# Kernel tuning notes

Hardware: AMD Instinct MI355X
Metric: run time of the kernel (lower is better)

## Reference

```python
"""Hybrid diffusion / flow-matching backbone: DEPTH layers with parallel head groups.

Each layer applies an adaLN-modulated RMSNorm, then ONE combined input projection whose
columns are split among three token mixers running side by side on the same normalised input:
  A) differential attention (6 heads, 2-D axial rotary),
  B) chunked spatial-gating MLP (gMLP style, 4 channel groups, 128-position chunks, bidirectional),
  C) multi-head latent attention (6 heads, low-rank q / kv compression, decoupled 2-D rotary key).
Head-group outputs are concatenated and sent through ONE output projection, gated residual add,
then an adaLN-modulated RMSNorm + squared-ReLU MLP, gated residual add.
Context tokens are an un-noised prefix through the same weights, modulated by c_ctx; they read
only context, latent tokens read context + latent in one softmax. Final RMSNorm on the latent stream.

Inputs: x (BATCH, SEQ, D_MODEL), c (BATCH, D_MODEL), ctx (BATCH, CTX_LEN, D_MODEL), c_ctx (D_MODEL,),
plus per-layer parameters stacked on a leading DEPTH axis.
Output: (BATCH, SEQ, D_MODEL) latent stream.
"""
import math
import jax, jax.numpy as jnp
from jax import lax
import numpy as np

D_MODEL = 2048
BATCH = 4
SEQ = 2048
DEPTH = 2

CTX_LEN = 256
GRID_W = 64
Q_BLOCK = 128
EPS = 1e-6
ROPE_THETA = 10000.0

DA_HEADS = 6
DA_QK_DIM = 64
DA_V_DIM = 2 * DA_QK_DIM
DA_WIDTH = DA_HEADS * DA_V_DIM
DA_QK_COLS = DA_HEADS * 2 * DA_QK_DIM
DA_SCALE = DA_QK_DIM ** -0.5

GM_GROUPS = 4
GM_CH = 128
GM_CHUNK = 128
GM_WIDTH = GM_GROUPS * GM_CH

MLA_HEADS = 6
MLA_Q_RANK = 512
MLA_KV_RANK = 512
MLA_NOPE = 128
MLA_ROPE = 64
MLA_V = 128
MLA_WIDTH = MLA_HEADS * MLA_V
MLA_SCALE = (MLA_NOPE + MLA_ROPE) ** -0.5

ROT_DIM = 64
MIX_WIDTH = DA_WIDTH + GM_WIDTH + MLA_WIDTH
IN_SIZES = (DA_QK_COLS, DA_QK_COLS, DA_WIDTH, GM_WIDTH, GM_WIDTH, MLA_Q_RANK, MLA_KV_RANK, MLA_ROPE)
IN_COLS = sum(IN_SIZES)
D_FF = 4 * D_MODEL


def rms_norm(x, g):
    xf = x.astype(jnp.float32)
    y = xf * lax.rsqrt(jnp.mean(xf * xf, axis=-1, keepdims=True) + EPS)
    return (y * g.astype(jnp.float32)).astype(x.dtype)


def modulate(h, shift, scale):
    return h * (1.0 + scale) + shift


def axial_rope_tables(rows):
    row = jnp.repeat(jnp.arange(rows, dtype=jnp.float32), GRID_W)
    col = jnp.tile(jnp.arange(GRID_W, dtype=jnp.float32), rows)
    n_f = ROT_DIM // 4
    inv = ROPE_THETA ** (-jnp.arange(n_f, dtype=jnp.float32) / n_f)
    ang = jnp.concatenate([row[:, None] * inv, col[:, None] * inv], axis=-1)
    return jnp.cos(ang), jnp.sin(ang)


def apply_rope(x, cos, sin):
    extra = x.ndim - 3
    cs = cos.reshape(cos.shape[:1] + (1,) * extra + cos.shape[1:]).astype(x.dtype)
    sn = sin.reshape(sin.shape[:1] + (1,) * extra + sin.shape[1:]).astype(x.dtype)
    xp = x.reshape(x.shape[:-1] + (x.shape[-1] // 2, 2))
    x0, x1 = xp[..., 0], xp[..., 1]
    return jnp.stack([x0 * cs - x1 * sn, x0 * sn + x1 * cs], axis=-1).reshape(x.shape)


def split_in(z):
    offs = [int(o) for o in np.cumsum(IN_SIZES)[:-1]]
    return jnp.split(z, offs, axis=-1)


def over_query_blocks(fn, *qs):
    b, n = qs[0].shape[:2]
    nb = n // Q_BLOCK
    blocks = tuple(jnp.moveaxis(q.reshape((b, nb, Q_BLOCK) + q.shape[2:]), 1, 0) for q in qs)
    out = lax.map(lambda blk: fn(*blk), blocks)
    out = jnp.moveaxis(out, 0, 1)
    return out.reshape((b, n) + out.shape[3:])


def diff_attention(q, k, v, lam, scale):
    s = jnp.einsum('bqhcd,bkhcd->bhcqk', q, k).astype(jnp.float32) * scale
    p = jax.nn.softmax(s, axis=-1)
    w = p[:, :, 0] - lam * p[:, :, 1]
    return jnp.einsum('bhqk,bkhd->bqhd', w.astype(v.dtype), v)


def mla_attention(q_nope, q_rope, k_nope, k_rope, v, scale):
    s = (jnp.einsum('bqhd,bkhd->bhqk', q_nope, k_nope)
         + jnp.einsum('bqhr,bkr->bhqk', q_rope, k_rope)).astype(jnp.float32) * scale
    p = jax.nn.softmax(s, axis=-1).astype(v.dtype)
    return jnp.einsum('bhqk,bkhd->bqhd', p, v)


def chunk_spatial_gating(u, v, w_spatial, b_spatial):
    b, n = u.shape[:2]
    vb = v.reshape(b, n // GM_CHUNK, GM_CHUNK, GM_GROUPS, GM_CH)
    mixed = jnp.einsum('gpq,bmqgc->bmpgc', w_spatial, vb) + b_spatial.T[None, None, :, :, None]
    return (u * mixed.reshape(b, n, GM_GROUPS, GM_CH)).reshape(b, n, GM_WIDTH)


def keys_values(z, g_mla_kv, w_mla_ukv, rope):
    b, n, _ = z.shape
    _, k, v, _, _, _, ckv, kr = split_in(z)
    k = k.reshape(b, n, DA_HEADS, 2, DA_QK_DIM)
    v = v.reshape(b, n, DA_HEADS, DA_V_DIM)
    kv = (rms_norm(ckv, g_mla_kv) @ w_mla_ukv).reshape(b, n, MLA_HEADS, MLA_NOPE + MLA_V)
    k_nope, v_mla = kv[..., :MLA_NOPE], kv[..., MLA_NOPE:]
    if rope is not None:
        cos, sin = rope
        k = apply_rope(k, cos, sin)
        kr = apply_rope(kr, cos, sin)
    return k, v, k_nope, kr, v_mla


def queries_and_gating(z, g_gm_v, w_spatial, b_spatial, g_mla_q, w_mla_uq, rope):
    b, n, _ = z.shape
    q, _, _, gu, gv, cq, _, _ = split_in(z)
    q = q.reshape(b, n, DA_HEADS, 2, DA_QK_DIM)
    qm = (rms_norm(cq, g_mla_q) @ w_mla_uq).reshape(b, n, MLA_HEADS, MLA_NOPE + MLA_ROPE)
    q_nope, q_rope = qm[..., :MLA_NOPE], qm[..., MLA_NOPE:]
    if rope is not None:
        cos, sin = rope
        q = apply_rope(q, cos, sin)
        q_rope = apply_rope(q_rope, cos, sin)
    u = jax.nn.gelu(gu, approximate=False).reshape(b, n, GM_GROUPS, GM_CH)
    v = rms_norm(jax.nn.gelu(gv, approximate=False).reshape(b, n, GM_GROUPS, GM_CH), g_gm_v)
    gated = chunk_spatial_gating(u, v, w_spatial, b_spatial)
    return q, q_nope, q_rope, gated


def diff_head_out(o, g_da_sub, lam_init):
    b, n = o.shape[:2]
    return (rms_norm(o, g_da_sub) * (1.0 - lam_init)).reshape(b, n, DA_WIDTH)


def sq_relu_mlp(h, w_fc1, w_fc2):
    return jnp.square(jax.nn.relu(h @ w_fc1)) @ w_fc2


def setup_inputs(seed: int = 0) -> dict:
    key = jax.random.key(seed)
    ks = jax.random.split(key, 25)
    f32 = jnp.float32

    def nrm(k, shape, scale):
        return jax.random.normal(k, shape, f32) * scale

    def gain(k, shape):
        return 1.0 + 0.02 * jax.random.normal(k, shape, f32)

    return {
        'x': nrm(ks[0], (BATCH, SEQ, D_MODEL), 1.0),
        'c': nrm(ks[1], (BATCH, D_MODEL), 1.0),
        'ctx': nrm(ks[2], (BATCH, CTX_LEN, D_MODEL), 1.0),
        'c_ctx': nrm(ks[3], (D_MODEL,), 1.0),
        'w_mod': nrm(ks[4], (DEPTH, D_MODEL, 6 * D_MODEL), 0.5 * D_MODEL ** -0.5),
        'b_mod': nrm(ks[5], (DEPTH, 6 * D_MODEL), 0.01),
        'g_norm_mix': gain(ks[6], (DEPTH, D_MODEL)),
        'g_norm_mlp': gain(ks[7], (DEPTH, D_MODEL)),
        'w_in': nrm(ks[8], (DEPTH, D_MODEL, IN_COLS), D_MODEL ** -0.5),
        'lam_q1': nrm(ks[9], (DEPTH, DA_QK_DIM), 0.1),
        'lam_k1': nrm(ks[10], (DEPTH, DA_QK_DIM), 0.1),
        'lam_q2': nrm(ks[11], (DEPTH, DA_QK_DIM), 0.1),
        'lam_k2': nrm(ks[12], (DEPTH, DA_QK_DIM), 0.1),
        'g_da_sub': gain(ks[13], (DEPTH, DA_V_DIM)),
        'g_gm_v': gain(ks[14], (DEPTH, GM_GROUPS, GM_CH)),
        'w_spatial': nrm(ks[15], (DEPTH, GM_GROUPS, GM_CHUNK, GM_CHUNK), GM_CHUNK ** -0.5),
        'b_spatial': gain(ks[16], (DEPTH, GM_GROUPS, GM_CHUNK)),
        'g_mla_q': gain(ks[17], (DEPTH, MLA_Q_RANK)),
        'w_mla_uq': nrm(ks[18], (DEPTH, MLA_Q_RANK, MLA_HEADS * (MLA_NOPE + MLA_ROPE)), MLA_Q_RANK ** -0.5),
        'g_mla_kv': gain(ks[19], (DEPTH, MLA_KV_RANK)),
        'w_mla_ukv': nrm(ks[20], (DEPTH, MLA_KV_RANK, MLA_HEADS * (MLA_NOPE + MLA_V)), MLA_KV_RANK ** -0.5),
        'w_out': nrm(ks[21], (DEPTH, MIX_WIDTH, D_MODEL), MIX_WIDTH ** -0.5),
        'w_fc1': nrm(ks[22], (DEPTH, D_MODEL, D_FF), D_MODEL ** -0.5),
        'w_fc2': nrm(ks[23], (DEPTH, D_FF, D_MODEL), D_FF ** -0.5),
        'g_final': gain(ks[24], (D_MODEL,)),
    }


def reference(x, c, ctx, c_ctx, w_mod, b_mod, g_norm_mix, g_norm_mlp, w_in,
              lam_q1, lam_k1, lam_q2, lam_k2, g_da_sub, g_gm_v, w_spatial, b_spatial,
              g_mla_q, w_mla_uq, g_mla_kv, w_mla_ukv, w_out, w_fc1, w_fc2, g_final):
    n = x.shape[1]
    rows = n // GRID_W
    rope = axial_rope_tables(rows)
    xc = ctx
    sc_lat = jax.nn.silu(c)
    sc_ctx = jax.nn.silu(c_ctx)

    for l in range(DEPTH):
        update_ctx = l < DEPTH - 1
        lam_init = 0.8 - 0.6 * math.exp(-0.3 * l)
        f32 = jnp.float32
        lam = (jnp.exp(jnp.sum(lam_q1[l].astype(f32) * lam_k1[l].astype(f32)))
               - jnp.exp(jnp.sum(lam_q2[l].astype(f32) * lam_k2[l].astype(f32))) + lam_init)

        mod = sc_lat @ w_mod[l] + b_mod[l]
        mod_c = sc_ctx @ w_mod[l] + b_mod[l]
        sh1, sc1, gt1, sh2, sc2, gt2 = jnp.split(mod[:, None, :], 6, axis=-1)
        csh1, csc1, cgt1, csh2, csc2, cgt2 = jnp.split(mod_c, 6, axis=-1)

        h = modulate(rms_norm(x, g_norm_mix[l]), sh1, sc1)
        hc = modulate(rms_norm(xc, g_norm_mix[l]), csh1, csc1)
        z = h @ w_in[l]
        zc = hc @ w_in[l]

        k, v, kn, kr, vm = keys_values(z, g_mla_kv[l], w_mla_ukv[l], rope)
        kc, vc, knc, krc, vmc = keys_values(zc, g_mla_kv[l], w_mla_ukv[l], None)
        q, qn, qr, gated = queries_and_gating(z, g_gm_v[l], w_spatial[l], b_spatial[l],
                                              g_mla_q[l], w_mla_uq[l], rope)

        k_all = jnp.concatenate([kc, k], axis=1)
        v_all = jnp.concatenate([vc, v], axis=1)
        kn_all = jnp.concatenate([knc, kn], axis=1)
        kr_all = jnp.concatenate([krc, kr], axis=1)
        vm_all = jnp.concatenate([vmc, vm], axis=1)
        o_da = over_query_blocks(lambda qb: diff_attention(qb, k_all, v_all, lam, DA_SCALE), q)
        o_mla = over_query_blocks(
            lambda qnb, qrb: mla_attention(qnb, qrb, kn_all, kr_all, vm_all, MLA_SCALE), qn, qr)
        heads = jnp.concatenate([diff_head_out(o_da, g_da_sub[l], lam_init), gated,
                                 o_mla.reshape(o_mla.shape[0], n, MLA_WIDTH)], axis=-1)
        x = x + gt1 * (heads @ w_out[l])

        h2 = modulate(rms_norm(x, g_norm_mlp[l]), sh2, sc2)
        x = x + gt2 * sq_relu_mlp(h2, w_fc1[l], w_fc2[l])

        if update_ctx:
            qc, qnc, qrc, gated_c = queries_and_gating(zc, g_gm_v[l], w_spatial[l], b_spatial[l],
                                                       g_mla_q[l], w_mla_uq[l], None)
            o_da_c = diff_attention(qc, kc, vc, lam, DA_SCALE)
            o_mla_c = mla_attention(qnc, qrc, knc, krc, vmc, MLA_SCALE)
            heads_c = jnp.concatenate([diff_head_out(o_da_c, g_da_sub[l], lam_init), gated_c,
                                       o_mla_c.reshape(o_mla_c.shape[0], CTX_LEN, MLA_WIDTH)], axis=-1)
            xc = xc + cgt1 * (heads_c @ w_out[l])
            h2c = modulate(rms_norm(xc, g_norm_mlp[l]), csh2, csc2)
            xc = xc + cgt2 * sq_relu_mlp(h2c, w_fc1[l], w_fc2[l])

    return rms_norm(x, g_final)
```

## Files before the change

kernel.hip:

```cpp
#include <hip/hip_runtime.h>
#include <hip/hip_cooperative_groups.h>
#include <cstdio>
#include <cstdint>
namespace cg = cooperative_groups;
namespace pg8 {
#define PG8_LAS __attribute__((address_space(3)))
typedef unsigned short bf16_t;
typedef short bf16x8 __attribute__((ext_vector_type(8)));
typedef float f32x4 __attribute__((ext_vector_type(4)));
typedef unsigned u32x4 __attribute__((ext_vector_type(4)));
constexpr int BM = 256, BK = 64, HALF = 128, HTB = HALF * BK * 2  , STAGE_BYTES = 8 * HTB, NXCD = 8, WGM = 8;

__host__ __device__ __forceinline__ int lds_byte(int r, int c) { const int st = (r >> 4) * 2 + (c >> 5), rr = r & 15, cc = c & 31, ob = rr * 64 + cc * 2; return st * 1024 + (ob ^ (((ob >> 9) & 1) << 5)); }
__host__ __device__ __forceinline__ void stage_rc(int b, int& R, int& C) { const int st = b / 1024, sb = b % 1024, swz = sb ^ (((sb >> 9) & 1) << 5); R = (st >> 1) * 16 + swz / 64; C = (st & 1) * 32 + (swz % 64) / 2; }
__host__ __device__ __forceinline__ int perm32(int rho) { const int n = rho >> 4, i = rho & 15; return 8 * (i >> 2) + 4 * n + (i & 3); }

struct Unit { int pm, pn, k0, ks; };
struct Gemm { const bf16_t* A; const bf16_t* Bt; int M, N, K, ld; };

__device__ __forceinline__ unsigned cvt_pk_bf16(float lo, float hi) { unsigned r; asm volatile("v_cvt_pk_bf16_f32 %0, %1, %2" : "=v"(r) : "v"(lo), "v"(hi)); return r; }
typedef float f32x2 __attribute__((ext_vector_type(2)));
__device__ __forceinline__ f32x2 gelu_pk(f32x2 v) {
    const f32x2 av = __builtin_elementwise_abs(v), d = av * 0.2316418882f + 1.0f;
    f32x2 t; t.x = __builtin_amdgcn_rcpf(d.x); t.y = __builtin_amdgcn_rcpf(d.y);
// ... 595 lines not shown
        } else {
            XB_SPIN(xb_ld(&bar[XB_XGEN(b.x)]) == gen, bar);
            __builtin_amdgcn_fence(__ATOMIC_ACQUIRE, "agent");
            asm volatile("s_waitcnt vmcnt(0)" ::: "memory");
        }
    }
    __syncthreads();
}

namespace att {
#define SBAR() __builtin_amdgcn_sched_barrier(0)
constexpr int V_TILE = 64 * 128 * 2, K_OFF = 2 * V_TILE, K_TILE_MAX = 64 * 192 * 2, WS_OFF = K_OFF + 2 * K_TILE_MAX;
constexpr int QR_OFF = WS_OFF + 2048;
constexpr float THR = 6.0f;
__device__ __forceinline__ int crow(int r, int hi) { return (r & 3) + 8 * (r >> 2) + 4 * hi; }
__device__ __forceinline__ int v_st(int k, int c) { const int kk = (k & ~0xC) | ((k & 4) << 1) | ((k & 8) >> 1); return ((kk >> 3) * 4 + (c >> 5)) * 512 + ((kk & 7) * 32 + (c & 31)) * 2; }
__device__ __forceinline__ int v_rd_base(int lane) { return ((lane & 3) << 3) | (((lane >> 2) & 3) << 6) | (((lane >> 4) & 1) << 5) | (((lane >> 5) & 1) << 8); }
constexpr int v_rd_off(int d0, int ks, int half) { return d0 * 512 + ks * 4096 + half * 2048; }
template <int OFF> __device__ __forceinline__ s16x4 tr_read(int vb) { s16x4 r; asm volatile("ds_read_b64_tr_b16 %0, %1 offset:%2" : "=&v"(r) : "v"(vb), "i"(OFF) : "memory"); return r; }
template <int D0> __device__ __forceinline__ void pv_one(f32x16& od, int vb, bf16x8 pa0, bf16x8 pa1, bf16x8 pa2, bf16x8 pa3) {
    const s16x4 l0 = tr_read<v_rd_off(D0, 0, 0)>(vb), h0 = tr_read<v_rd_off(D0, 0, 1)>(vb), l1 = tr_read<v_rd_off(D0, 1, 0)>(vb), h1 = tr_read<v_rd_off(D0, 1, 1)>(vb);
    const s16x4 l2 = tr_read<v_rd_off(D0, 2, 0)>(vb), h2 = tr_read<v_rd_off(D0, 2, 1)>(vb), l3 = tr_read<v_rd_off(D0, 3, 0)>(vb), h3 = tr_read<v_rd_off(D0, 3, 1)>(vb);
    asm volatile("s_waitcnt lgkmcnt(0)" ::: "memory"); SBAR();
#define PK(L, H) (bf16x8){L[0], L[1], L[2], L[3], H[0], H[1], H[2], H[3]}
    od = __builtin_amdgcn_mfma_f32_32x32x16_bf16(pa0, PK(l0, h0), od, 0, 0, 0);
    od = __builtin_amdgcn_mfma_f32_32x32x16_bf16(pa1, PK(l1, h1), od, 0, 0, 0);
    od = __builtin_amdgcn_mfma_f32_32x32x16_bf16(pa2, PK(l2, h2), od, 0, 0, 0);
    od = __builtin_amdgcn_mfma_f32_32x32x16_bf16(pa3, PK(l3, h3), od, 0, 0, 0);
#undef PK
}

template <int KS> __device__ __forceinline__ void v_read8(int vb, s16x4 (&L)[4], s16x4 (&H)[4]) {
    L[0] = tr_read<v_rd_off(0, KS, 0)>(vb); H[0] = tr_read<v_rd_off(0, KS, 1)>(vb); L[1] = tr_read<v_rd_off(1, KS, 0)>(vb); H[1] = tr_read<v_rd_off(1, KS, 1)>(vb);
    L[2] = tr_read<v_rd_off(2, KS, 0)>(vb); H[2] = tr_read<v_rd_off(2, KS, 1)>(vb); L[3] = tr_read<v_rd_off(3, KS, 0)>(vb); H[3] = tr_read<v_rd_off(3, KS, 1)>(vb);
}
#define PKV(L, H) (bf16x8){L[0], L[1], L[2], L[3], H[0], H[1], H[2], H[3]}
__device__ __forceinline__ void pv_mma4(f32x16 (&o)[4], bf16x8 pa, const s16x4 (&L)[4], const s16x4 (&H)[4]) {
    o[0] = __builtin_amdgcn_mfma_f32_32x32x16_bf16(pa, PKV(L[0], H[0]), o[0], 0, 0, 0);
    o[1] = __builtin_amdgcn_mfma_f32_32x32x16_bf16(pa, PKV(L[1], H[1]), o[1], 0, 0, 0);
    o[2] = __builtin_amdgcn_mfma_f32_32x32x16_bf16(pa, PKV(L[2], H[2]), o[2], 0, 0, 0);
    o[3] = __builtin_amdgcn_mfma_f32_32x32x16_bf16(pa, PKV(L[3], H[3]), o[3], 0, 0, 0);
}
__device__ __forceinline__ void pv_all(f32x16 (&o)[4], int vb, bf16x8 pa0, bf16x8 pa1, bf16x8 pa2, bf16x8 pa3) {
    s16x4 LA[4], HA[4], LB[4], HB[4];
    v_read8<0>(vb, LA, HA); v_read8<1>(vb, LB, HB);
    asm volatile("s_waitcnt lgkmcnt(8)" ::: "memory"); SBAR(); pv_mma4(o, pa0, LA, HA); SBAR();
    v_read8<2>(vb, LA, HA);
    asm volatile("s_waitcnt lgkmcnt(8)" ::: "memory"); SBAR(); pv_mma4(o, pa1, LB, HB); SBAR();
    v_read8<3>(vb, LB, HB);
    asm volatile("s_waitcnt lgkmcnt(8)" ::: "memory"); SBAR(); pv_mma4(o, pa2, LA, HA); SBAR();
    asm volatile("s_waitcnt lgkmcnt(0)" ::: "memory"); SBAR(); pv_mma4(o, pa3, LB, HB);
}
#undef PKV
template <int DQK> __device__ __forceinline__ int k_off(int r, int c) { return r * (DQK * 2) + ((c ^ ((r >> 1) & 7)) << 4); }

template <int DQK>
__device__ __forceinline__ void attn_pass(f32x16 (&o)[4], const bf16* __restrict__ Qw, int ldq, const bf16* __restrict__ Kb, int ldk, const bf16* __restrict__ Vb, int ldv, int NT, LAS unsigned char* lds) {
    constexpr int KT = 64 * DQK * 2, NKC = DQK / 8, NKS = (64 * NKC) / NTHR, ND = DQK / 16;
    int tid_ = threadIdx.x; asm volatile("" : "+v"(tid_)); const int tid = tid_, wid = tid >> 6, lane = tid & 63, r32 = lane & 31, hi = lane >> 5;
    LAS unsigned char* V_lds = lds; LAS unsigned char* K_lds = lds + K_OFF;
    LAS float* wsf = (LAS float*)(lds + WS_OFF) + wid * 64;
    constexpr int NDR = ND < 8 ? ND : 8;
    bf16x8 qr[NDR];
#pragma unroll
    for (int d0 = 0; d0 < NDR; ++d0) qr[d0] = *(const bf16x8*)(Qw + (size_t)r32 * ldq + d0 * 16 + hi * 8);
    LAS unsigned char* qpark = lds + QR_OFF + wid * 4096 + lane * 16;
#pragma unroll
    for (int d0 = NDR; d0 < ND; ++d0) *(LAS bf16x8*)(qpark + (d0 - NDR) * 1024) = *(const bf16x8*)(Qw + (size_t)r32 * ldq + d0 * 16 + hi * 8);
    unsigned kgo[NKS]; int klo[NKS];
#pragma unroll
    for (int i = 0; i < NKS; ++i) { const int idx = tid + NTHR * i, r = idx / NKC, c = idx - r * NKC; kgo[i] = (unsigned)(r * ldk + c * 8) * 2u; klo[i] = k_off<DQK>(r, c); }
    const int sr = tid >> 4, sc = (tid & 15) * 8, vst0 = v_st(sr, sc), vst1 = v_st(32 + sr, sc);
    const unsigned vgo0 = (unsigned)(sr * ldv + sc) * 2u, vgo1 = (unsigned)((32 + sr) * ldv + sc) * 2u;
    const int vb0 = (int)(uintptr_t)V_lds + v_rd_base(lane);
    bf16x8 ksA[NKS], vsA0, vsA1, ksB[NKS], vsB0, vsB1;
#define SLOAD(S, k0) do { const char* kt_ = (const char*)(Kb + (size_t)(k0) * ldk); const char* vt_ = (const char*)(Vb + (size_t)(k0) * ldv); \
        _Pragma("unroll") for (int i_ = 0; i_ < NKS; ++i_) ks##S[i_] = *(const bf16x8*)(kt_ + kgo[i_]); \
        vs##S##0 = *(const bf16x8*)(vt_ + vgo0); vs##S##1 = *(const bf16x8*)(vt_ + vgo1); } while (0)
#define SWRITE(S, buf) do { _Pragma("unroll") for (int i_ = 0; i_ < NKS; ++i_) *(LAS bf16x8*)(K_lds + (buf) * KT + klo[i_]) = ks##S[i_]; \
        *(LAS bf16x8*)(V_lds + (buf) * V_TILE + vst0) = vs##S##0; *(LAS bf16x8*)(V_lds + (buf) * V_TILE + vst1) = vs##S##1; } while (0)
    float m_reg = -1e30f, l_reg = 0.f;
#pragma unroll
    for (int d = 0; d < 4; ++d) o[d] = f32x16{};
#define TILE(buf) do { \
        f32x16 p0 = f32x16{}, p1 = f32x16{}; \
        { const LAS unsigned char* Kt = K_lds + (buf) * KT; \
          _Pragma("unroll") for (int d0 = 0; d0 < ND; ++d0) { \
              const bf16x8 b0 = *(const LAS bf16x8*)(Kt + k_off<DQK>(r32, 2 * d0 + hi)), b1 = *(const LAS bf16x8*)(Kt + k_off<DQK>(32 + r32, 2 * d0 + hi)); \
              bf16x8 qf; if (d0 < NDR) qf = qr[d0 < NDR ? d0 : 0]; else qf = *(const LAS bf16x8*)(qpark + (d0 - NDR) * 1024); \
              p0 = __builtin_amdgcn_mfma_f32_32x32x16_bf16(b0, qf, p0, 0, 0, 0); \
              p1 = __builtin_amdgcn_mfma_f32_32x32x16_bf16(b1, qf, p1, 0, 0, 0); } } \
        float pmax = p0[0]; \
        _Pragma("unroll") for (int r = 1; r < 16; ++r) pmax = fmaxf(pmax, p0[r]); \
        _Pragma("unroll") for (int r = 0; r < 16; ++r) pmax = fmaxf(pmax, p1[r]); \
        { auto rr = __builtin_amdgcn_permlane32_swap(__float_as_uint(pmax), __float_as_uint(pmax), false, false); pmax = fmaxf(__uint_as_float(rr[0]), __uint_as_float(rr[1])); } \
        float alpha = 1.f; \
        if (!__all(pmax - m_reg <= THR)) { const float mn = fmaxf(m_reg, pmax); alpha = __builtin_amdgcn_exp2f(m_reg - mn); m_reg = mn; \
            if (hi == 0) wsf[r32] = alpha; asm volatile("s_waitcnt lgkmcnt(0)" ::: "memory"); \
            _Pragma("unroll") for (int r = 0; r < 16; ++r) { const float a = wsf[crow(r, hi)]; \
                _Pragma("unroll") for (int d = 0; d < 4; ++d) o[d][r] *= a; } \
            asm volatile("s_waitcnt lgkmcnt(0)" ::: "memory"); } \
        float ps = 0.f; \
        _Pragma("unroll") for (int r = 0; r < 16; ++r) { p0[r] = __builtin_amdgcn_exp2f(p0[r] - m_reg); p1[r] = __builtin_amdgcn_exp2f(p1[r] - m_reg); ps += p0[r] + p1[r]; } \
        { auto rr = __builtin_amdgcn_permlane32_swap(__float_as_uint(ps), __float_as_uint(ps), false, false); ps = __uint_as_float(rr[0]) + __uint_as_float(rr[1]); } \
        l_reg = l_reg * alpha + ps; \
        bf16x8 pa0, pa1, pa2, pa3; \
        PK4(p0, 0, pa0); PK4(p0, 8, pa1); PK4(p1, 0, pa2); PK4(p1, 8, pa3); \
        SBAR(); \
        { const int vb = vb0 + (buf) * V_TILE; \
          if constexpr (DQK == 64) pv_all(o, vb, pa0, pa1, pa2, pa3); else { pv_one<0>(o[0], vb, pa0, pa1, pa2, pa3); pv_one<1>(o[1], vb, pa0, pa1, pa2, pa3); pv_one<2>(o[2], vb, pa0, pa1, pa2, pa3); pv_one<3>(o[3], vb, pa0, pa1, pa2, pa3); } } \
    } while (0)
#define PK4(P, BASE, OUT) do { unsigned a0 = cvtpk(P[BASE + 0], P[BASE + 1]), a1 = cvtpk(P[BASE + 2], P[BASE + 3]); \
        unsigned b0 = cvtpk(P[BASE + 4], P[BASE + 5]), b1 = cvtpk(P[BASE + 6], P[BASE + 7]); \
        auto r0 = __builtin_amdgcn_permlane32_swap(a0, b0, false, false); auto r1 = __builtin_amdgcn_permlane32_swap(a1, b1, false, false); \
        u32x4 w = {r0[0], r1[0], r0[1], r1[1]}; OUT = __builtin_bit_cast(bf16x8, w); } while (0)
    if constexpr (DQK == 64) {
    SLOAD(A, 0); SLOAD(B, 64); SWRITE(A, 0); __syncthreads();
    for (int j = 0; j < NT; j += 2) {
        { const int t2 = (j + 2 < NT) ? j + 2 : NT - 2; SLOAD(A, t2 * 64); }
        TILE(0);
        SWRITE(B, 1);
        __syncthreads();
        { const int t3 = (j + 3 < NT) ? j + 3 : NT - 1; SLOAD(B, t3 * 64); }
        TILE(1);
        SWRITE(A, 0);
        __syncthreads();
    }
    } else {
    SLOAD(A, 0); SWRITE(A, 0); __syncthreads();
    for (int j = 0; j < NT; j += 2) {
        SLOAD(A, (j + 1) * 64);
        TILE(0);
        SWRITE(A, 1);
        __syncthreads();
        if (j + 2 < NT) SLOAD(A, (j + 2) * 64);
        TILE(1);
        if (j + 2 < NT) SWRITE(A, 0);
        __syncthreads();
    }
    }
#undef PK4
#undef TILE
    if (hi == 0) wsf[32 + r32] = l_reg; asm volatile("s_waitcnt lgkmcnt(0)" ::: "memory");
#pragma unroll
    for (int r = 0; r < 16; ++r) { const float rl = 1.0f / wsf[32 + crow(r, hi)];
#pragma unroll
        for (int d = 0; d < 4; ++d) o[d][r] *= rl; }
    asm volatile("s_waitcnt lgkmcnt(0)" ::: "memory");
#undef SLOAD
#undef SWRITE
}


__device__ __forceinline__ void store_o(const f32x16 (&o)[4], const float (&rs)[16], const float (&gcol)[4], bf16* dst, int ld, LAS unsigned char* lds, int wid, int lane) {
    const int r32 = lane & 31, hi = lane >> 5;
    LAS unsigned short* stg = (LAS unsigned short*)(lds + wid * 8192);
#pragma unroll
    for (int d = 0; d < 4; ++d)
#pragma unroll
        for (int r = 0; r < 16; ++r) stg[crow(r, hi) * 128 + d * 32 + r32] = (unsigned short)(cvtpk(o[d][r] * rs[r] * gcol[d], 0.f) & 0xffffu);
    asm volatile("s_waitcnt lgkmcnt(0)" ::: "memory");
    bf16* p = dst + (size_t)(lane >> 4) * ld + (lane & 15) * 8;
#pragma unroll
    for (int i = 0; i < 8; ++i) { const u32x4 v = *(const LAS u32x4*)(stg + (i * 4 + (lane >> 4)) * 128 + (lane & 15) * 8); *(u32x4*)p = v; p += 4 * (size_t)ld; asm volatile("" : "+v"(p)); }
}

__device__ __forceinline__ void da_unit(const Args& A, const Frame& F, int l, int q0, int k0, int NT, int h) {
    int tid_ = threadIdx.x; asm volatile("" : "+v"(tid_)); const int tid = tid_, wid = tid >> 6, lane = tid & 63, r32 = lane & 31, hi = lane >> 5;
    const bf16* Q = WSP(bf16, WS_QDA); const bf16* K = WSP(bf16, WS_KDA); const bf16* V = WSP(bf16, WS_VDA);
    float* stash = WSP(float, WS_STASH) + ((size_t)blockIdx.x * NTHR + tid) * 64;
    const float lam = WSP(float, WS_SCAL)[l]; const float lam_init = 0.8f - 0.6f * expf(-0.3f * (float)l);
    f32x16 o[4];
    attn_pass<64>(o, Q + (size_t)(q0 + wid * 32) * 768 + (2 * h) * 64, 768, K + (size_t)k0 * 768 + (2 * h) * 64, 768, V + (size_t)k0 * 768 + h * 128, 768, NT, F.lds);
#pragma unroll
    for (int d = 0; d < 4; ++d)
#pragma unroll
        for (int r = 0; r < 16; r += 4) *(f32x4*)(stash + d * 16 + r) = (f32x4){o[d][r], o[d][r + 1], o[d][r + 2], o[d][r + 3]};
    attn_pass<64>(o, Q + (size_t)(q0 + wid * 32) * 768 + (2 * h + 1) * 64, 768, K + (size_t)k0 * 768 + (2 * h + 1) * 64, 768, V + (size_t)k0 * 768 + h * 128, 768, NT, F.lds);
    float ss[16];
#pragma unroll
    for (int r = 0; r < 16; ++r) ss[r] = 0.f;
#pragma unroll
    for (int d = 0; d < 4; ++d) {
#pragma unroll
        for (int r = 0; r < 16; r += 4) { const f32x4 s4 = *(const f32x4*)(stash + d * 16 + r);
#pragma unroll
            for (int e = 0; e < 4; ++e) { const float v = s4[e] - lam * o[d][r + e]; o[d][r + e] = v; ss[r + e] += v * v; } }
        asm volatile("" ::: "memory"); SBAR(); }
#pragma unroll
    for (int r = 0; r < 16; ++r) { float s = ss[r]; s += __shfl_xor(s, 1); s += __shfl_xor(s, 2); s += __shfl_xor(s, 4); s += __shfl_xor(s, 8); s += __shfl_xor(s, 16);
        ss[r] = (1.0f / sqrtf(s * (1.f / 128.f) + EPS)) * (1.f - lam_init); }
    const float* gs = inp<I_GDASUB>() + l * 128;
    float gcol[4];
#pragma unroll
    for (int d = 0; d < 4; ++d) gcol[d] = gs[d * 32 + r32];
    store_o(o, ss, gcol, WSP(bf16, WS_HEADS) + (size_t)(q0 + wid * 32) * DM + h * 128, DM, F.lds, wid, lane);
    __syncthreads();
}
__device__ __forceinline__ void mla_unit(const Args& A, const Frame& F, int q0, int k0, int NT, int h) {
    int tid_ = threadIdx.x; asm volatile("" : "+v"(tid_)); const int tid = tid_, wid = tid >> 6, lane = tid & 63, r32 = lane & 31, hi = lane >> 5;
    f32x16 o[4];
    attn_pass<192>(o, WSP(bf16, WS_QMLA) + (size_t)(q0 + wid * 32) * 1152 + h * 192, 1152, WSP(bf16, WS_KMLA) + (size_t)k0 * 1152 + h * 192, 1152, WSP(bf16, WS_VMLA) + (size_t)k0 * 768 + h * 128, 768, NT, F.lds);
    float rs[16], gcol[4];
#pragma unroll
    for (int r = 0; r < 16; ++r) rs[r] = 1.f;
#pragma unroll
    for (int d = 0; d < 4; ++d) gcol[d] = 1.f;
    store_o(o, rs, gcol, WSP(bf16, WS_HEADS) + (size_t)(q0 + wid * 32) * DM + 1280 + h * 128, DM, F.lds, wid, lane);
    __syncthreads();
}
__device__ __forceinline__ void da_latent(const Args& A, const Frame& F, int l, int v) { const int bh = v >> 3, qb = v & 7, b = bh / 6, h = bh - b * 6; da_unit(A, F, l, b * TOK + CTX + qb * 256, b * TOK, 36, h); }
__device__ __forceinline__ void da_ctx(const Args& A, const Frame& F, int l, int v) { const int b = v / 6, h = v - b * 6; da_unit(A, F, l, b * TOK, b * TOK, 4, h); }
__device__ __forceinline__ void mla_latent(const Args& A, const Frame& F, int v) { const int bh = v >> 3, qb = v & 7, b = bh / 6, h = bh - b * 6; mla_unit(A, F, b * TOK + CTX + qb * 256, b * TOK, 36, h); }
__device__ __forceinline__ void mla_ctx(const Args& A, const Frame& F, int v) { const int b = v / 6, h = v - b * 6; mla_unit(A, F, b * TOK, b * TOK, 4, h); }
__device__ __forceinline__ void mla_phase(const Args& A, const Frame& F, bool with_ctx) {
    const int nun = with_ctx ? 216 : 192;
    for (int un = F.vcu; un < nun; un += F.G) {
        if (un < 192) { const int bh = un >> 3, qb = un & 7, b = bh / 6, h = bh - b * 6; mla_unit(A, F, b * TOK + CTX + qb * 256, b * TOK, 36, h); }
        else { const int v = un - 192, b = v / 6, h = v - b * 6; mla_unit(A, F, b * TOK, b * TOK, 4, h); }
    }
}

__device__ __forceinline__ void gate_unit(const Args& A, const Frame& F, int l, int ch, int g) {
    int tid_ = threadIdx.x; asm volatile("" : "+v"(tid_)); const int tid = tid_, wid = tid >> 6, lane = tid & 63, r32 = lane & 31, hi = lane >> 5;
    const int r0 = ch * 128;
    LAS unsigned char* img = F.lds;
    { const int sc = (tid & 15) * 8; const float* gain = inp<I_GGMV>() + (l * 4 + g) * 128 + sc; const f32x4 g0 = *(const f32x4*)gain, g1 = *(const f32x4*)(gain + 4);
#pragma unroll
      for (int i = 0; i < 4; ++i) { const int q = (tid >> 4) + 32 * i, row = r0 + q;
          const float* src = WSP(float, WS_GV) + (size_t)row * 512 + g * 128 + sc; const f32x4 a = *(const f32x4*)src, b = *(const f32x4*)(src + 4);
          const f32x4 sq = *(const f32x4*)(WSP(float, WS_GVSS) + (size_t)row * 16 + g * 4); const float rs = 1.0f / sqrtf(((sq[0] + sq[1]) + (sq[2] + sq[3])) * (1.f / 128.f) + EPS);
          *(LAS u32x4*)(img + (q >> 6) * V_TILE + v_st(q & 63, sc)) = pack8(a * rs * g0, b * rs * g1); } }
    __syncthreads();
    const int pb = wid & 3, chh = wid >> 2;
    const bf16* Wsg = WSP(bf16, WS_WSP) + ((size_t)(l * 4 + g) * 128 + pb * 32 + r32) * 128 + hi * 8;
    f32x16 acc0 = f32x16{}, acc1 = f32x16{};
    const int vb0 = (int)(uintptr_t)img + v_rd_base(lane);
#pragma unroll
    for (int t = 0; t < 2; ++t) {
        const bf16x8 a0 = *(const bf16x8*)(Wsg + t * 64), a1 = *(const bf16x8*)(Wsg + t * 64 + 16), a2 = *(const bf16x8*)(Wsg + t * 64 + 32), a3 = *(const bf16x8*)(Wsg + t * 64 + 48);
        const int vb = vb0 + t * V_TILE;
        if (chh == 0) { pv_one<0>(acc0, vb, a0, a1, a2, a3); pv_one<1>(acc1, vb, a0, a1, a2, a3); }
        else          { pv_one<2>(acc0, vb, a0, a1, a2, a3); pv_one<3>(acc1, vb, a0, a1, a2, a3); }
    }
    const float* bs = inp<I_BSP>() + (l * 4 + g) * 128 + pb * 32;
    LAS float* mix = (LAS float*)(F.lds + 2 * V_TILE);
#pragma unroll
    for (int r = 0; r < 16; ++r) { const int p = crow(r, hi); const float bias = bs[p]; LAS float* mp = mix + (pb * 32 + p) * 128 + chh * 64 + r32; mp[0] = acc0[r] + bias; mp[32] = acc1[r] + bias; }
    __syncthreads();
    { const int sc = (tid & 15) * 8; const float* up = WSP(float, WS_U) + (size_t)(r0 + (tid >> 4)) * 512 + g * 128 + sc; bf16* hp = WSP(bf16, WS_HEADS) + (size_t)(r0 + (tid >> 4)) * DM + 768 + g * 128 + sc;
#pragma unroll
      for (int i = 0; i < 4; ++i) { const LAS float* mp = mix + ((tid >> 4) + 32 * i) * 128 + sc; const f32x4 m0 = *(const LAS f32x4*)mp, m1 = *(const LAS f32x4*)(mp + 4);
          const f32x4 u0 = *(const f32x4*)up, u1 = *(const f32x4*)(up + 4); *(u32x4*)hp = pack8(u0 * m0, u1 * m1);
          up += 32 * 512; hp += 32 * (size_t)DM; asm volatile("" : "+v"(up), "+v"(hp)); } }
    __syncthreads();
}
#undef SBAR
}

#ifndef MK_SPLIT
#define MK_SPLIT 0
#endif
constexpr int PH_PER_LAYER = 8, PH_FINAL = 2 + PH_PER_LAYER * DEPTH, N_PHASES = PH_FINAL + 1;

__global__ void __launch_bounds__(NTHR, 2) fwd_kernel(Args args) {
    extern __shared__ __attribute__((aligned(16))) unsigned char lds_raw[];
    cg::grid_group grid = cg::this_grid();
    Frame F;
    F.lds = (LAS unsigned char*)lds_raw;
    F.G = gridDim.x; { const int bx = blockIdx.x; F.vcu = (F.G % 8 == 0) ? (bx % 8) * (F.G / 8) + bx / 8 : bx; }
    const Args& A = args;
    F.out = args.out; F.ws = args.ws;
    const int lo = args.ph_lo, hi = args.ph_hi;
#ifndef PH_MASK
#define PH_MASK 0x7ff
#endif
#define PHM(j) (((PH_MASK) >> (j)) & 1)
#ifndef RPT_MASK
#define RPT_MASK 0
#endif
#define NREP(j) ((((RPT_MASK) >> (j)) & 1) ? 2 : 1)
#define IN(k) (lo <= (k) && (k) < hi)
#define SEAM(k) do { if (IN(k) && IN((k) + ((k) == 0 ? 2 : 1))) xcd_barrier(xb); } while (0)
    const float* ropetab = WSP(float, WS_ROPE);
    volatile LAS unsigned* MISC = (volatile LAS unsigned*)(F.lds + 131072);
    if (threadIdx.x < 64) MISC[threadIdx.x] = 0u;
    unsigned* barw = (unsigned*)(F.ws + WS_BAR);
    __syncthreads();
    if (args.ph_lo < 0) grid.sync();
    XcdBarrier xb = xcd_barrier_post(barw, MISC + 8);

    for (int rep_ = 0; rep_ < NREP(0); ++rep_) { if (rep_) xcd_barrier(xb); if (PHM(0) && IN(0)) { p0_prologue(A, F); } } SEAM(0);

    for (int l = 0; l < DEPTH; ++l) {
        const int pb = 2 + PH_PER_LAYER * l; const bool last = (l == DEPTH - 1); const bool first = (l == 0);
        const float* modl = WSP(float, WS_MOD) + (size_t)l * 5 * MODW;
        for (int rep_ = 0; rep_ < NREP(2); ++rep_) { if (rep_) xcd_barrier(xb); if (PHM(2) && IN(pb + 0)) { norm_phase(A, F, l, first ? 1 : 0, inp<I_GMIX>() + l * DM, 0, first ? nullptr : WSP(float, WS_SLAB), false); } } SEAM(pb + 0);
        for (int rep_ = 0; rep_ < NREP(3); ++rep_) { if (rep_) xcd_barrier(xb); if (PHM(3) && IN(pb + 1)) {
            pg8::Gemm g{WSP(bf16, WS_HN), WSP(bf16, WS_WIN) + (size_t)l * NZP * DM, M, NZP, DM, DM}; TileOrder S; S.init(NZP, F.G, (int)blockIdx.x, 0);
            EpiZ E{F.ws, ropetab};
            pg8::gemm_phase<EpiZ, TileOrder, true, true>(F.lds, g, S, E);
            if (DEFER_CONV && !last) {
                const int nun = 36 * (NZP / 256), rem = nun % F.G, nidle = rem ? F.G - rem : F.G, cid = rem ? (int)blockIdx.x - rem : (int)blockIdx.x;
                if (cid >= 0) { __syncthreads(); mod_gemv(A, F, l + 1, cid, nidle); __syncthreads(); }
            }
        } } SEAM(pb + 1);
        for (int rep_ = 0; rep_ < NREP(4); ++rep_) { if (rep_) xcd_barrier(xb); if (PHM(4) && IN(pb + 2)) {
            const bool split = F.G == 256; const int xg = F.vcu >> 5, xl = F.vcu & 31; const bool isaux = !split || xl >= 24;
            const int naux = split ? 64 : F.G, caux = split ? xg * 8 + (xl - 24) : F.vcu, catt = xg * 24 + xl;
            if (!isaux) { att::da_latent(A, F, l, catt); }
            else {
                { pg8::Gemm g{WSP(bf16, WS_CKV), WSP(bf16, WS_WUKV) + (size_t)l * NUKV * RANK, M, NUKV, RANK, RANK}; TileOrder S; S.init(NUKV, naux, split ? (xl - 24) * 8 + xg : caux, 0);
                  EpiKV E{F.ws}; pg8::gemm_phase<EpiKV, TileOrder, true, true>(F.lds, g, S, E); }
                { pg8::Gemm g{WSP(bf16, WS_CQ), WSP(bf16, WS_WUQ) + (size_t)l * NUQP * RANK, M, NUQP, RANK, RANK}; TileOrder S; S.init(NUQP, naux, split ? (xl - 24) * 8 + xg : caux, last ? 1 : 0);
                  EpiQ E{F.ws, ropetab}; pg8::gemm_phase<EpiQ, TileOrder, true, true>(F.lds, g, S, E); }
                for (int un = caux; un < 72 * 4; un += naux) { const int ch = un >> 2, g = un & 3; if (last && (ch % 18) < 2) continue; att::gate_unit(A, F, l, ch, g); }
                if (!last) for (int un = caux; un < 24; un += naux) att::da_ctx(A, F, l, un);
                if (!split) for (int un = caux; un < 192; un += naux) att::da_latent(A, F, l, un);
                if (DEFER_CONV) { __syncthreads(); conv_weights(A, F, l, J_OUT, caux, naux); __syncthreads(); }
            }
        } } SEAM(pb + 2);
        for (int rep_ = 0; rep_ < NREP(5); ++rep_) { if (rep_) xcd_barrier(xb); if (PHM(5) && IN(pb + 3)) {
            const bool split = F.G == 256; const int xg = F.vcu >> 5, xl = F.vcu & 31; const bool isaux = !split || xl >= 24;
            const int naux = split ? 64 : F.G, caux = split ? xg * 8 + (xl - 24) : F.vcu, catt = xg * 24 + xl;
            if (split) { if (!isaux) att::mla_latent(A, F, catt); else if (!last && caux < 24) att::mla_ctx(A, F, caux); }
            else att::mla_phase(A, F, !last);
            if (DEFER_CONV && isaux) { __syncthreads(); conv_weights(A, F, l, last ? (J_FC1 | J_FC2) : J_FC1, caux, naux); __syncthreads(); }
        } } SEAM(pb + 3);
        for (int rep_ = 0; rep_ < NREP(6); ++rep_) { if (rep_) xcd_barrier(xb); if (PHM(6) && IN(pb + 4)) {
            { pg8::Gemm g{WSP(bf16, WS_HEADS), WSP(bf16, WS_WOUT) + (size_t)l * DM * DM, M, DM, DM, DM}; TileOrder S; S.init(DM, F.G, (int)blockIdx.x, 1);
              EpiResid E{F.ws, inp<I_X>(), inp<I_CTX>(), modl + 2 * DM, first, NREP(6) == 2 && rep_ == 0};
              pg8::gemm_phase<EpiResid, TileOrder, true, true>(F.lds, g, S, E); }
            if (!last) {
              pg8::Gemm g{WSP(bf16, WS_HEADS), WSP(bf16, WS_WOUT) + (size_t)l * DM * DM, M, DM, DM / 8, DM}; TileOrder S; S.init(DM, F.G, (int)blockIdx.x, 3, 8, DM / 8);
              EpiSlab E{WSP(float, WS_SLAB), modl + 4 * MODW + 2 * DM};
              pg8::gemm_phase<EpiSlab, TileOrder, true, true>(F.lds, g, S, E); }
        } } SEAM(pb + 4);
        for (int rep_ = 0; rep_ < NREP(7); ++rep_) { if (rep_) xcd_barrier(xb); if (PHM(7) && IN(pb + 5)) { norm_phase(A, F, l, first ? 2 : 0, inp<I_GMLP>() + l * DM, 3 * DM, last ? nullptr : WSP(float, WS_SLAB), last); } } SEAM(pb + 5);
        for (int rep_ = 0; rep_ < NREP(8); ++rep_) { if (rep_) xcd_barrier(xb); if (PHM(8) && IN(pb + 6)) {
            pg8::Gemm g{WSP(bf16, WS_HN), WSP(bf16, WS_WFC1) + (size_t)l * FF * DM, M, FF, DM, DM}; TileOrder S; S.init(FF, F.G, (int)blockIdx.x, last ? 1 : 0);
            EpiFc1 E{F.ws};
            pg8::gemm_phase<EpiFc1, TileOrder, true, true>(F.lds, g, S, E);
            if (DEFER_CONV && !last) {
                const int nun = 36 * (FF / 256), rem = nun % F.G, nidle = rem ? F.G - rem : F.G, cid = rem ? (int)blockIdx.x - rem : (int)blockIdx.x;
                if (cid >= 0) { __syncthreads(); conv_weights(A, F, l, J_FC2, cid, nidle); conv_weights(A, F, l + 1, J_IN | J_UQ | J_UKV, cid, nidle); __syncthreads(); }
            }
        } } SEAM(pb + 6);
        for (int rep_ = 0; rep_ < NREP(9); ++rep_) { if (rep_) xcd_barrier(xb); if (PHM(9) && IN(pb + 7)) {
            { pg8::Gemm g{WSP(bf16, WS_ACT), WSP(bf16, WS_WFC2) + (size_t)l * DM * FF, M, DM, FF, FF}; TileOrder S; S.init(DM, F.G, (int)blockIdx.x, 1);
              EpiResid E{F.ws, inp<I_X>(), inp<I_CTX>(), modl + 5 * DM, false, NREP(9) == 2 && rep_ == 0};
              pg8::gemm_phase<EpiResid, TileOrder, true, true>(F.lds, g, S, E); }
            if (!last) {
              pg8::Gemm g{WSP(bf16, WS_ACT), WSP(bf16, WS_WFC2) + (size_t)l * DM * FF, M, DM, FF / 8, FF}; TileOrder S; S.init(DM, F.G, (int)blockIdx.x, 3, 8, FF / 8);
              EpiSlab E{WSP(float, WS_SLAB), modl + 4 * MODW + 5 * DM};
              pg8::gemm_phase<EpiSlab, TileOrder, true, true>(F.lds, g, S, E); }
        } } SEAM(pb + 7);
    }
    for (int rep_ = 0; rep_ < NREP(10); ++rep_) { if (rep_) xcd_barrier(xb); if (PHM(10) && IN(PH_FINAL)) { final_norm_phase(A, F); } }
#undef IN
#undef SEAM
}

extern "C" void kernel_launch(void* const* d_in, const int* in_sizes, int n_in, void* d_out, int out_size, void* d_ws, size_t ws_size, hipStream_t stream) {
    static int grid = 0;
    if (grid == 0) {
        if (n_in != N_IN || ws_size < WS_END || out_size != NB * SEQ * DM) { fprintf(stderr, "kernel_launch: unexpected shapes: n_in %d ws %zu (need %zu) out %d\n", n_in, ws_size, (size_t)WS_END, out_size); grid = -1; return; }
        int dev = 0, cus = 0, per_cu = 0;
        if (hipGetDevice(&dev) != hipSuccess || hipDeviceGetAttribute(&cus, hipDeviceAttributeMultiprocessorCount, dev) != hipSuccess) { fprintf(stderr, "kernel_launch: device query failed\n"); grid = -1; return; }
        if (hipFuncSetAttribute((const void*)fwd_kernel, hipFuncAttributeMaxDynamicSharedMemorySize, LDS_BYTES) != hipSuccess) { fprintf(stderr, "kernel_launch: hipFuncSetAttribute failed\n"); grid = -1; return; }
        if (hipOccupancyMaxActiveBlocksPerMultiprocessor(&per_cu, (const void*)fwd_kernel, NTHR, LDS_BYTES) != hipSuccess || per_cu < 1) { fprintf(stderr, "kernel_launch: occupancy query says %d blocks/CU\n", per_cu); (void)hipGetLastError(); per_cu = 1; }
        grid = cus * per_cu; if (grid > 256) grid = 256;
        grid -= grid % 8;
        fprintf(stderr, "kernel_launch: cus %d per_cu %d grid %d\n", cus, per_cu, grid);
    }
    if (grid <= 0) return;
    if (hipMemsetAsync((char*)d_ws + WS_BAR, 0, 16384 + (size_t)DEPTH * 5 * MODW * 4, stream) != hipSuccess) { fprintf(stderr, "kernel_launch: memset failed\n"); return; }
    Args a{};
    for (int i = 0; i < N_IN; ++i) a.in[i] = (const float*)d_in[i];
    a.out = (float*)d_out; a.ws = (unsigned char*)d_ws;
#if MK_SPLIT
    for (int p = 0; p < N_PHASES; ++p) {
        a.ph_lo = p; a.ph_hi = p + 1; void* kargs[] = {&a};
        hipError_t e = hipLaunchCooperativeKernel((const void*)fwd_kernel, dim3(grid), dim3(NTHR), kargs, LDS_BYTES, stream);
        if (e != hipSuccess) { fprintf(stderr, "kernel_launch: launch of phase %d failed: %s\n", p, hipGetErrorString(e)); break; }
    }
#else
    a.ph_lo = 0; a.ph_hi = N_PHASES; void* kargs[] = {&a};
    hipError_t e = hipLaunchCooperativeKernel((const void*)fwd_kernel, dim3(grid), dim3(NTHR), kargs, LDS_BYTES, stream);
    if (e != hipSuccess) fprintf(stderr, "kernel_launch: cooperative launch failed: %s (grid %d)\n", hipGetErrorString(e), grid);
#endif
}
```

Baseline: 2.374 ms.

## Software-pipeline diff-attention pass and rebalance aux work across phases

Adds a specialised attn_pass64 for the differential-attention head that double-buffers K/V tiles in LDS and interleaves QK^T, softmax and PV across two tiles, so global loads and exp work overlap with MFMA. It also moves the gMLP gate units from the DA-attention phase into the MLA phase's auxiliary blocks, and moves last-layer FC2 weight conversion into idle blocks of the input-projection GEMM phase. The aim is to shorten the critical path of the attention phase and spread auxiliary work over otherwise idle blocks. The extra register pressure from holding two score tiles and the changed phase balance could reduce occupancy or move the bottleneck to the MLA phase.

```diff
diff --git a/kernel.hip b/kernel.hip
--- a/kernel.hip
+++ b/kernel.hip
@@ -771,6 +771,90 @@
 }
 
 
+__device__ __forceinline__ void attn_pass64(f32x16 (&o)[4], const bf16* __restrict__ Qw, int ldq, const bf16* __restrict__ Kb, int ldk, const bf16* __restrict__ Vb, int ldv, int NT, LAS unsigned char* lds) {
+    constexpr int KT = 64 * 64 * 2;
+    int tid_ = threadIdx.x; asm volatile("" : "+v"(tid_)); const int tid = tid_, wid = tid >> 6, lane = tid & 63, r32 = lane & 31, hi = lane >> 5;
+    LAS unsigned char* V_lds = lds; LAS unsigned char* K_lds = lds + K_OFF;
+    LAS float* wsf = (LAS float*)(lds + WS_OFF) + wid * 64;
+    bf16x8 qr[4];
+#pragma unroll
+    for (int d0 = 0; d0 < 4; ++d0) qr[d0] = *(const bf16x8*)(Qw + (size_t)r32 * ldq + d0 * 16 + hi * 8);
+    const int kr_ = tid >> 3, kc_ = tid & 7; const unsigned kgo = (unsigned)(kr_ * ldk + kc_ * 8) * 2u; const int klo = k_off<64>(kr_, kc_);
+    const int sr = tid >> 4, sc = (tid & 15) * 8, vst0 = v_st(sr, sc), vst1 = v_st(32 + sr, sc);
+    const unsigned vgo0 = (unsigned)(sr * ldv + sc) * 2u, vgo1 = (unsigned)((32 + sr) * ldv + sc) * 2u;
+    const int vb0 = (int)(uintptr_t)V_lds + v_rd_base(lane);
+    bf16x8 ksE, vsE0, vsE1, ksO, vsO0, vsO1;
+#define SLOAD(S, k0) do { const char* kt_ = (const char*)(Kb + (size_t)(k0) * ldk); const char* vt_ = (const char*)(Vb + (size_t)(k0) * ldv); \
+        ks##S = *(const bf16x8*)(kt_ + kgo); vs##S##0 = *(const bf16x8*)(vt_ + vgo0); vs##S##1 = *(const bf16x8*)(vt_ + vgo1); } while (0)
+#define SWRITE(S, buf) do { *(LAS bf16x8*)(K_lds + (buf) * KT + klo) = ks##S; *(LAS bf16x8*)(V_lds + (buf) * V_TILE + vst0) = vs##S##0; *(LAS bf16x8*)(V_lds + (buf) * V_TILE + vst1) = vs##S##1; } while (0)
+#define QKT(P0, P1, buf) do { const LAS unsigned char* Kt = K_lds + (buf) * KT; P0 = f32x16{}; P1 = f32x16{}; \
+        _Pragma("unroll") for (int d0 = 0; d0 < 4; ++d0) { \
+            const bf16x8 b0 = *(const LAS bf16x8*)(Kt + k_off<64>(r32, 2 * d0 + hi)), b1 = *(const LAS bf16x8*)(Kt + k_off<64>(32 + r32, 2 * d0 + hi)); \
+            P0 = __builtin_amdgcn_mfma_f32_32x32x16_bf16(b0, qr[d0], P0, 0, 0, 0); P1 = __builtin_amdgcn_mfma_f32_32x32x16_bf16(b1, qr[d0], P1, 0, 0, 0); } } while (0)
+#define PARTSM(P0, P1, AL) do { float pmax = P0[0]; \
+        _Pragma("unroll") for (int r = 1; r < 16; ++r) pmax = fmaxf(pmax, P0[r]); \
+        _Pragma("unroll") for (int r = 0; r < 16; ++r) pmax = fmaxf(pmax, P1[r]); \
+        { auto rr = __builtin_amdgcn_permlane32_swap(__float_as_uint(pmax), __float_as_uint(pmax), false, false); pmax = fmaxf(__uint_as_float(rr[0]), __uint_as_float(rr[1])); } \
+        if (__builtin_expect(__all(pmax - m_reg <= THR), 1)) { AL = 1.f; } else { const float mn = fmaxf(m_reg, pmax); AL = __builtin_amdgcn_exp2f(m_reg - mn); m_reg = mn; } \
+        _Pragma("unroll") for (int r = 0; r < 16; ++r) { P0[r] -= m_reg; P1[r] -= m_reg; } \
+        _Pragma("unroll") for (int r = 0; r < 16; ++r) P0[r] = __builtin_amdgcn_exp2f(P0[r]); } while (0)
+#define PK4(P, BASE, OUT) do { unsigned a0 = cvtpk(P[BASE + 0], P[BASE + 1]), a1 = cvtpk(P[BASE + 2], P[BASE + 3]); \
+        unsigned b0 = cvtpk(P[BASE + 4], P[BASE + 5]), b1 = cvtpk(P[BASE + 6], P[BASE + 7]); \
+        auto r0 = __builtin_amdgcn_permlane32_swap(a0, b0, false, false); auto r1 = __builtin_amdgcn_permlane32_swap(a1, b1, false, false); \
+        u32x4 w = {r0[0], r1[0], r0[1], r1[1]}; OUT = __builtin_bit_cast(bf16x8, w); } while (0)
+#define FINSM(P0, P1, AL) do { \
+        _Pragma("unroll") for (int r = 0; r < 16; ++r) P1[r] = __builtin_amdgcn_exp2f(P1[r]); \
+        float ps = 0.f; _Pragma("unroll") for (int r = 0; r < 16; ++r) ps += P0[r]; _Pragma("unroll") for (int r = 0; r < 16; ++r) ps += P1[r]; \
+        { auto rr = __builtin_amdgcn_permlane32_swap(__float_as_uint(ps), __float_as_uint(ps), false, false); ps = __uint_as_float(rr[0]) + __uint_as_float(rr[1]); } \
+        l_reg = l_reg * AL + ps; PK4(P0, 0, pa0); PK4(P0, 8, pa1); PK4(P1, 0, pa2); PK4(P1, 8, pa3); } while (0)
+#define RESC(AL) do { if (__any((AL) < 1.f)) { if (hi == 0) wsf[r32] = (AL); asm volatile("s_waitcnt lgkmcnt(0)" ::: "memory"); \
+        _Pragma("unroll") for (int r = 0; r < 16; ++r) { const float a = wsf[crow(r, hi)]; _Pragma("unroll") for (int d = 0; d < 4; ++d) o[d][r] *= a; } \
+        asm volatile("s_waitcnt lgkmcnt(0)" ::: "memory"); } } while (0)
+    float m_reg = -1e30f, l_reg = 0.f;
+#pragma unroll
+    for (int d = 0; d < 4; ++d) o[d] = f32x16{};
+    f32x16 pA0, pA1, pB0, pB1; float alA, alB; bf16x8 pa0, pa1, pa2, pa3;
+    SLOAD(E, 0); SLOAD(O, 64); SWRITE(E, 0); __syncthreads();
+    QKT(pA0, pA1, 0); PARTSM(pA0, pA1, alA);
+    SLOAD(E, 128);
+    SWRITE(O, 1); __syncthreads();
+    RESC(alA);
+    for (int j = 1; j + 1 < NT; j += 2) {
+        SBAR(); QKT(pB0, pB1, 1);
+        FINSM(pA0, pA1, alA); SBAR();
+        { const int t = (j + 2 < NT) ? j + 2 : NT - 1; SLOAD(O, t * 64); } SBAR();
+        pv_all(o, vb0, pa0, pa1, pa2, pa3); PARTSM(pB0, pB1, alB);
+        __syncthreads(); SWRITE(E, 0);
+        RESC(alB); __syncthreads();
+        SBAR(); QKT(pA0, pA1, 0);
+        FINSM(pB0, pB1, alB); SBAR();
+        { const int t = (j + 3 < NT) ? j + 3 : NT - 2; SLOAD(E, t * 64); } SBAR();
+        pv_all(o, vb0 + V_TILE, pa0, pa1, pa2, pa3); PARTSM(pA0, pA1, alA);
+        __syncthreads(); if (j + 2 < NT) SWRITE(O, 1);
+        RESC(alA); __syncthreads();
+    }
+    SBAR(); QKT(pB0, pB1, 1);
+    FINSM(pA0, pA1, alA); SBAR();
+    pv_all(o, vb0, pa0, pa1, pa2, pa3); PARTSM(pB0, pB1, alB);
+    RESC(alB);
+    FINSM(pB0, pB1, alB); SBAR();
+    pv_all(o, vb0 + V_TILE, pa0, pa1, pa2, pa3);
+    __syncthreads();
+    if (hi == 0) wsf[32 + r32] = l_reg; asm volatile("s_waitcnt lgkmcnt(0)" ::: "memory");
+#pragma unroll
+    for (int r = 0; r < 16; ++r) { const float rl = 1.0f / wsf[32 + crow(r, hi)];
+#pragma unroll
+        for (int d = 0; d < 4; ++d) o[d][r] *= rl; }
+    asm volatile("s_waitcnt lgkmcnt(0)" ::: "memory");
+#undef SLOAD
+#undef SWRITE
+#undef QKT
+#undef PARTSM
+#undef PK4
+#undef FINSM
+#undef RESC
+}
+
 __device__ __forceinline__ void store_o(const f32x16 (&o)[4], const float (&rs)[16], const float (&gcol)[4], bf16* dst, int ld, LAS unsigned char* lds, int wid, int lane) {
     const int r32 = lane & 31, hi = lane >> 5;
     LAS unsigned short* stg = (LAS unsigned short*)(lds + wid * 8192);
@@ -790,12 +874,12 @@
     float* stash = WSP(float, WS_STASH) + ((size_t)blockIdx.x * NTHR + tid) * 64;
     const float lam = WSP(float, WS_SCAL)[l]; const float lam_init = 0.8f - 0.6f * expf(-0.3f * (float)l);
     f32x16 o[4];
-    attn_pass<64>(o, Q + (size_t)(q0 + wid * 32) * 768 + (2 * h) * 64, 768, K + (size_t)k0 * 768 + (2 * h) * 64, 768, V + (size_t)k0 * 768 + h * 128, 768, NT, F.lds);
+    attn_pass64(o, Q + (size_t)(q0 + wid * 32) * 768 + (2 * h) * 64, 768, K + (size_t)k0 * 768 + (2 * h) * 64, 768, V + (size_t)k0 * 768 + h * 128, 768, NT, F.lds);
 #pragma unroll
     for (int d = 0; d < 4; ++d)
 #pragma unroll
         for (int r = 0; r < 16; r += 4) *(f32x4*)(stash + d * 16 + r) = (f32x4){o[d][r], o[d][r + 1], o[d][r + 2], o[d][r + 3]};
-    attn_pass<64>(o, Q + (size_t)(q0 + wid * 32) * 768 + (2 * h + 1) * 64, 768, K + (size_t)k0 * 768 + (2 * h + 1) * 64, 768, V + (size_t)k0 * 768 + h * 128, 768, NT, F.lds);
+    attn_pass64(o, Q + (size_t)(q0 + wid * 32) * 768 + (2 * h + 1) * 64, 768, K + (size_t)k0 * 768 + (2 * h + 1) * 64, 768, V + (size_t)k0 * 768 + h * 128, 768, NT, F.lds);
     float ss[16];
 #pragma unroll
     for (int r = 0; r < 16; ++r) ss[r] = 0.f;
@@ -919,9 +1003,9 @@
             pg8::Gemm g{WSP(bf16, WS_HN), WSP(bf16, WS_WIN) + (size_t)l * NZP * DM, M, NZP, DM, DM}; TileOrder S; S.init(NZP, F.G, (int)blockIdx.x, 0);
             EpiZ E{F.ws, ropetab};
             pg8::gemm_phase<EpiZ, TileOrder, true, true>(F.lds, g, S, E);
-            if (DEFER_CONV && !last) {
+            if (DEFER_CONV) {
                 const int nun = 36 * (NZP / 256), rem = nun % F.G, nidle = rem ? F.G - rem : F.G, cid = rem ? (int)blockIdx.x - rem : (int)blockIdx.x;
-                if (cid >= 0) { __syncthreads(); mod_gemv(A, F, l + 1, cid, nidle); __syncthreads(); }
+                if (cid >= 0) { __syncthreads(); if (!last) mod_gemv(A, F, l + 1, cid, nidle); else conv_weights(A, F, l, J_FC2, cid, nidle); __syncthreads(); }
             }
         } } SEAM(pb + 1);
         for (int rep_ = 0; rep_ < NREP(4); ++rep_) { if (rep_) xcd_barrier(xb); if (PHM(4) && IN(pb + 2)) {
@@ -933,7 +1017,6 @@
                   EpiKV E{F.ws}; pg8::gemm_phase<EpiKV, TileOrder, true, true>(F.lds, g, S, E); }
                 { pg8::Gemm g{WSP(bf16, WS_CQ), WSP(bf16, WS_WUQ) + (size_t)l * NUQP * RANK, M, NUQP, RANK, RANK}; TileOrder S; S.init(NUQP, naux, split ? (xl - 24) * 8 + xg : caux, last ? 1 : 0);
                   EpiQ E{F.ws, ropetab}; pg8::gemm_phase<EpiQ, TileOrder, true, true>(F.lds, g, S, E); }
-                for (int un = caux; un < 72 * 4; un += naux) { const int ch = un >> 2, g = un & 3; if (last && (ch % 18) < 2) continue; att::gate_unit(A, F, l, ch, g); }
                 if (!last) for (int un = caux; un < 24; un += naux) att::da_ctx(A, F, l, un);
                 if (!split) for (int un = caux; un < 192; un += naux) att::da_latent(A, F, l, un);
                 if (DEFER_CONV) { __syncthreads(); conv_weights(A, F, l, J_OUT, caux, naux); __syncthreads(); }
@@ -944,7 +1027,8 @@
             const int naux = split ? 64 : F.G, caux = split ? xg * 8 + (xl - 24) : F.vcu, catt = xg * 24 + xl;
             if (split) { if (!isaux) att::mla_latent(A, F, catt); else if (!last && caux < 24) att::mla_ctx(A, F, caux); }
             else att::mla_phase(A, F, !last);
-            if (DEFER_CONV && isaux) { __syncthreads(); conv_weights(A, F, l, last ? (J_FC1 | J_FC2) : J_FC1, caux, naux); __syncthreads(); }
+            if (isaux) for (int un = caux; un < 72 * 4; un += naux) { const int ch = un >> 2, g = un & 3; if (last && (ch % 18) < 2) continue; att::gate_unit(A, F, l, ch, g); }
+            if (DEFER_CONV && isaux) { __syncthreads(); conv_weights(A, F, l, J_FC1, caux, naux); __syncthreads(); }
         } } SEAM(pb + 3);
         for (int rep_ = 0; rep_ < NREP(6); ++rep_) { if (rep_) xcd_barrier(xb); if (PHM(6) && IN(pb + 4)) {
             { pg8::Gemm g{WSP(bf16, WS_HEADS), WSP(bf16, WS_WOUT) + (size_t)l * DM * DM, M, DM, DM, DM}; TileOrder S; S.init(DM, F.G, (int)blockIdx.x, 1);
```

After: 2.333 ms (median of 2 runs). No clear change (-1.7%).
